# Optimization experiments

Measured on AMD Instinct MI355X. Metric: run time of the kernel, lower is better.

Reference implementation:

```python
"""One layer of a hybrid diffusion / flow-matching backbone over latent tokens with a context prefix.

Inputs:
  x     (BATCH, SEQ, D_MODEL)      noisy latent tokens on a flattened grid (row = t // GRID_W, col = t % GRID_W)
  c     (BATCH, D_MODEL)           per-sample conditioning vector (adaLN for latent tokens)
  ctx   (BATCH, CTX_LEN, D_MODEL)  context token sequence (un-noised prefix of the same trunk, no positions)
  c_ctx (D_MODEL,)                 learned constant conditioning vector for context tokens
  + per-layer weights stacked along a leading DEPTH axis.
Output: latent stream (BATCH, SEQ, D_MODEL).

Per layer:
  token-mixing sub-layer: adaLN-modulated RMSNorm -> ONE combined input projection whose columns are
    partitioned into [attention k | attention v | attention q | gMLP u | gMLP v | gate_attn | gate_gmlp];
    branch A: grouped-query attention, QK-RMSNorm, 2-D axial rotary on latent tokens, bidirectional,
              latent queries read all latent keys + all context keys in one softmax (128-query blocks);
    branch B: chunked gMLP spatial gating u * (W_s norm(v) + b), 128-token chunks, per head-group W_s;
    each branch projected to D_MODEL, merged by per-channel sigmoid gates, then one output projection,
    added to the residual with the adaLN gate.
  channel sub-layer: adaLN-modulated RMSNorm -> squared-ReLU MLP (4*D_MODEL) -> gated residual.
Context tokens use the same weights, modulated by c_ctx, and read only context tokens.
"""
import jax, jax.numpy as jnp
from jax import lax
import numpy as np

D_MODEL = 1024
BATCH = 4
SEQ = 8192
DEPTH = 1

GRID_W = 64
CTX_LEN = 256
HEAD_DIM = 64
N_Q_HEADS = 8
N_KV_HEADS = 2
Q_PER_KV = N_Q_HEADS // N_KV_HEADS
ATTN_WIDTH = N_Q_HEADS * HEAD_DIM
GM_GROUPS = 8
GM_GROUP_DIM = 64
GM_WIDTH = GM_GROUPS * GM_GROUP_DIM
CHUNK = 128
Q_BLOCK = 128
D_FF = 4 * D_MODEL
ROPE_THETA = 10000.0
ROT_AXIS_DIM = HEAD_DIM // 2
EPS = 1e-6
N_MOD = 6

K_W = N_KV_HEADS * HEAD_DIM
V_W = N_KV_HEADS * HEAD_DIM
KV_COLS = K_W + V_W
Q_W = ATTN_WIDTH
U_W = GM_WIDTH
VG_W = GM_WIDTH
GA_W = D_MODEL
GB_W = D_MODEL
D_IN = KV_COLS + Q_W + U_W + VG_W + GA_W + GB_W
REST_SPLITS = tuple(int(s) for s in np.cumsum([Q_W, U_W, VG_W, GA_W]))


def rmsnorm(x, g):
    xf = x.astype(jnp.float32)
    y = xf * lax.rsqrt(jnp.mean(xf * xf, axis=-1, keepdims=True) + EPS)
    return (y * g.astype(jnp.float32)).astype(x.dtype)


def modulate(x, g, shift, scale):
    return rmsnorm(x, g) * (1 + scale) + shift


def axial_rope_tables(n_tokens, dtype):
    rows = n_tokens // GRID_W
    row = jnp.repeat(jnp.arange(rows, dtype=jnp.float32), GRID_W)
    col = jnp.tile(jnp.arange(GRID_W, dtype=jnp.float32), rows)
    inv = ROPE_THETA ** (-jnp.arange(0, ROT_AXIS_DIM, 2, dtype=jnp.float32) / ROT_AXIS_DIM)
    ang = jnp.concatenate([row[:, None] * inv, col[:, None] * inv], axis=-1)
    return jnp.cos(ang).astype(dtype), jnp.sin(ang).astype(dtype)


def apply_rope(x, cos, sin):
    x1, x2 = x[..., :HEAD_DIM // 2], x[..., HEAD_DIM // 2:]
    return jnp.concatenate([x1 * cos - x2 * sin, x2 * cos + x1 * sin], axis=-1)


def q_heads(p):
    b, n, _ = p.shape
    return p.reshape(b, n, N_KV_HEADS, Q_PER_KV, HEAD_DIM).transpose(0, 2, 3, 1, 4)


def kv_heads(p):
    b, n, _ = p.shape
    return p.reshape(b, n, N_KV_HEADS, HEAD_DIM).transpose(0, 2, 1, 3)


def merge_heads(o):
    b, kv, g, n, d = o.shape
    return o.transpose(0, 3, 1, 2, 4).reshape(b, n, kv * g * d)


def attend(q, k, v):
    s = jnp.einsum('bkgqd,bknd->bkgqn', q, k, preferred_element_type=jnp.float32)
    p = jax.nn.softmax(s, axis=-1).astype(v.dtype)
    return jnp.einsum('bkgqn,bknd->bkgqd', p, v)


def attend_blocked(q, k, v):
    b, kv, g, n, d = q.shape
    nb = n // Q_BLOCK
    qb = jnp.moveaxis(q.reshape(b, kv, g, nb, Q_BLOCK, d), 3, 0)
    ob = lax.map(lambda blk: attend(blk, k, v), qb)
    return jnp.moveaxis(ob, 0, 3).reshape(b, kv, g, n, d)


def gmlp_spatial(u, v, gm_norm_g, gm_ws, gm_bs):
    b, n, _ = u.shape
    nc = n // CHUNK
    vg = v.reshape(b, nc, CHUNK, GM_GROUPS, GM_GROUP_DIM)
    vg = rmsnorm(vg, gm_norm_g)
    s = jnp.einsum('gpq,bnqgc->bnpgc', gm_ws.astype(vg.dtype), vg) + gm_bs.T[:, :, None].astype(vg.dtype)
    return u * s.reshape(b, n, GM_WIDTH)


def branch_merge(attn_o, gm_o, ga_logit, gb_logit, w_br_attn, w_br_gm, w_out):
    y = jax.nn.sigmoid(ga_logit) * (attn_o @ w_br_attn) + jax.nn.sigmoid(gb_logit) * (gm_o @ w_br_gm)
    return y @ w_out


def sq_relu_mlp(h, w1, w2):
    return jnp.square(jax.nn.relu(h @ w1)) @ w2


def setup_inputs(seed: int = 0) -> dict:
    key = jax.random.key(seed)
    ks = jax.random.split(key, 20)
    f32 = jnp.float32
    nrm = lambda k, shape, s: jax.random.normal(k, shape, f32) * s
    return {
        "x": nrm(ks[0], (BATCH, SEQ, D_MODEL), 1.0),
        "c": nrm(ks[1], (BATCH, D_MODEL), 1.0),
        "ctx": nrm(ks[2], (BATCH, CTX_LEN, D_MODEL), 1.0),
        "c_ctx": nrm(ks[3], (D_MODEL,), 1.0),
        "w_mod": nrm(ks[4], (DEPTH, D_MODEL, N_MOD * D_MODEL), 0.02),
        "b_mod": nrm(ks[5], (DEPTH, N_MOD * D_MODEL), 0.02),
        "norm1_g": 1.0 + nrm(ks[6], (DEPTH, D_MODEL), 0.02),
        "norm2_g": 1.0 + nrm(ks[7], (DEPTH, D_MODEL), 0.02),
        "w_in": nrm(ks[8], (DEPTH, D_MODEL, D_IN), D_MODEL ** -0.5),
        "q_norm_g": 1.0 + nrm(ks[9], (DEPTH, HEAD_DIM), 0.02),
        "k_norm_g": 1.0 + nrm(ks[10], (DEPTH, HEAD_DIM), 0.02),
        "gm_norm_g": 1.0 + nrm(ks[11], (DEPTH, GM_GROUPS, GM_GROUP_DIM), 0.02),
        "gm_ws": nrm(ks[12], (DEPTH, GM_GROUPS, CHUNK, CHUNK), CHUNK ** -0.5),
        "gm_bs": 1.0 + nrm(ks[13], (DEPTH, GM_GROUPS, CHUNK), 0.02),
        "w_br_attn": nrm(ks[14], (DEPTH, ATTN_WIDTH, D_MODEL), ATTN_WIDTH ** -0.5),
        "w_br_gm": nrm(ks[15], (DEPTH, GM_WIDTH, D_MODEL), GM_WIDTH ** -0.5),
        "w_out": nrm(ks[16], (DEPTH, D_MODEL, D_MODEL), D_MODEL ** -0.5),
        "w_ff1": nrm(ks[17], (DEPTH, D_MODEL, D_FF), D_MODEL ** -0.5),
        "w_ff2": nrm(ks[18], (DEPTH, D_FF, D_MODEL), D_FF ** -0.5),
    }


def reference(x, c, ctx, c_ctx, w_mod, b_mod, norm1_g, norm2_g, w_in, q_norm_g, k_norm_g,
              gm_norm_g, gm_ws, gm_bs, w_br_attn, w_br_gm, w_out, w_ff1, w_ff2):
    n_tok = x.shape[1]
    cos, sin = axial_rope_tables(n_tok, x.dtype)
    q_scale = HEAD_DIM ** -0.5
    ctx_s = ctx
    for l in range(DEPTH):
        more_layers = l + 1 < DEPTH
        mod_x = jax.nn.silu(c) @ w_mod[l] + b_mod[l]
        sh1, sc1, g1, sh2, sc2, g2 = jnp.split(mod_x[:, None, :], N_MOD, axis=-1)
        mod_c = jax.nn.silu(c_ctx) @ w_mod[l] + b_mod[l]
        sh1c, sc1c, g1c, sh2c, sc2c, g2c = jnp.split(mod_c, N_MOD, axis=-1)

        h_c = modulate(ctx_s, norm1_g[l], sh1c, sc1c)
        n_cols = D_IN if more_layers else KV_COLS
        p_c = h_c @ w_in[l][:, :n_cols]
        k_c = rmsnorm(kv_heads(p_c[..., :K_W]), k_norm_g[l])
        v_c = kv_heads(p_c[..., K_W:KV_COLS])

        h_x = modulate(x, norm1_g[l], sh1, sc1)
        p_x = h_x @ w_in[l]
        k_x = apply_rope(rmsnorm(kv_heads(p_x[..., :K_W]), k_norm_g[l]), cos, sin)
        v_x = kv_heads(p_x[..., K_W:KV_COLS])
        q_x, u_x, vg_x, ga_x, gb_x = jnp.split(p_x[..., KV_COLS:], REST_SPLITS, axis=-1)
        q_x = apply_rope(rmsnorm(q_heads(q_x), q_norm_g[l]), cos, sin) * q_scale
        k_all = jnp.concatenate([k_c, k_x], axis=2)
        v_all = jnp.concatenate([v_c, v_x], axis=2)
        attn_x = merge_heads(attend_blocked(q_x, k_all, v_all))
        gm_x = gmlp_spatial(jax.nn.gelu(u_x), jax.nn.gelu(vg_x), gm_norm_g[l], gm_ws[l], gm_bs[l])
        x = x + g1 * branch_merge(attn_x, gm_x, ga_x, gb_x, w_br_attn[l], w_br_gm[l], w_out[l])

        h2 = modulate(x, norm2_g[l], sh2, sc2)
        x = x + g2 * sq_relu_mlp(h2, w_ff1[l], w_ff2[l])

        if more_layers:
            q_c, u_c, vg_c, ga_c, gb_c = jnp.split(p_c[..., KV_COLS:], REST_SPLITS, axis=-1)
            q_c = rmsnorm(q_heads(q_c), q_norm_g[l]) * q_scale
            attn_c = merge_heads(attend(q_c, k_c, v_c))
            gm_c = gmlp_spatial(jax.nn.gelu(u_c), jax.nn.gelu(vg_c), gm_norm_g[l], gm_ws[l], gm_bs[l])
            ctx_s = ctx_s + g1c * branch_merge(attn_c, gm_c, ga_c, gb_c, w_br_attn[l], w_br_gm[l], w_out[l])
            h2c = modulate(ctx_s, norm2_g[l], sh2c, sc2c)
            ctx_s = ctx_s + g2c * sq_relu_mlp(h2c, w_ff1[l], w_ff2[l])
    return x
```

## Files before the change

kernel.hip:

```cpp
#include <hip/hip_runtime.h>
#include <cstdio>
#include <cstdint>

typedef unsigned short bf16_t;

constexpr int DM = 1024, BATCH = 4, SEQ = 8192, GRID_W = 64, CTX = 256, HD = 64, NQH = 8, NKVH = 2;
constexpr int MTOK = BATCH * SEQ;
constexpr int MCTX = BATCH * CTX;
constexpr int NKEY = CTX + SEQ;
constexpr int D_IN = 3840, D_FF = 4096, NMOD = 6 * DM;
constexpr int COL_K = 0, COL_V = 128, COL_Q = 256, COL_U = 768, COL_VG = 1280, COL_GA = 1792, COL_GB = 2816;
constexpr float EPS = 1e-6f;
constexpr float QSCALE_LOG2E = 0.125f * 1.4426950408889634f;

constexpr size_t MiB = 1u << 20;
constexpr size_t WS_CTL = 0;
constexpr size_t WS_MOD = 1 * MiB;
constexpr size_t WS_CVEC = WS_MOD + 128 * 1024;
constexpr size_t WS_ROPE = WS_CVEC + 64 * 1024;
constexpr size_t WS_WIN = 2 * MiB, WS_WM = 10 * MiB, WS_WOUT = 12 * MiB, WS_W1 = 14 * MiB, WS_W2 = 22 * MiB, WS_WS = 30 * MiB, WS_SSQ = 31 * MiB;
constexpr size_t WS_XN = 34 * MiB;
constexpr size_t WS_Y = WS_XN;
constexpr size_t WS_K = 100 * MiB, WS_V = 109 * MiB;
constexpr size_t WS_GA = 118 * MiB, WS_GB = 182 * MiB;
// ... 12 lines not shown
__device__ __forceinline__ float wave_sum(float v) {
#pragma unroll
    for (int o = 1; o < 64; o <<= 1) v += __shfl_xor(v, o);
    return v;
}


namespace pg8 {
#define PG8_LAS __attribute__((address_space(3)))
typedef short bf16x8 __attribute__((ext_vector_type(8)));
typedef float f32x4 __attribute__((ext_vector_type(4)));
typedef unsigned u32x4 __attribute__((ext_vector_type(4)));
typedef unsigned u32x2 __attribute__((ext_vector_type(2)));
typedef int v4i_t __attribute__((ext_vector_type(4)));
constexpr int BM = 256, BK = 64, HALF = 128, HTB = HALF * BK * 2  , STAGE_BYTES = 8 * HTB, NXCD = 8, WGM = 8;

__host__ __device__ __forceinline__ int lds_byte(int r, int c) { const int st = (r >> 4) * 2 + (c >> 5), rr = r & 15, cc = c & 31, ob = rr * 64 + cc * 2; return st * 1024 + (ob ^ (((ob >> 9) & 1) << 5)); }
__host__ __device__ __forceinline__ void stage_rc(int b, int& R, int& C) { const int st = b / 1024, sb = b % 1024, swz = sb ^ (((sb >> 9) & 1) << 5); R = (st >> 1) * 16 + swz / 64; C = (st & 1) * 32 + (swz % 64) / 2; }
__host__ __device__ __forceinline__ int perm32(int rho) { const int n = rho >> 4, i = rho & 15; return 8 * (i >> 2) + 4 * n + (i & 3); }

struct Unit { int pm, pn, ko, keep; long bofs; };
struct Gemm { const bf16_t* A; const bf16_t* Bt; int lda, ldb, K; };

struct TileOrder {
    int nM, nN, nwg;
    __device__ __forceinline__ void init(int nM_, int nN_) { nM = nM_; nN = nN_; nwg = nM * nN; }
    __device__ __forceinline__ void tile(int L, int& pm, int& pn) const {
        int wgid = L; { const int q = nwg / NXCD, r = nwg % NXCD, xcd = wgid % NXCD, off = wgid / NXCD; wgid = (xcd < r ? xcd * (q + 1) : r * (q + 1) + (xcd - r) * q) + off; }
        const int nig = WGM * nN, gid = wgid / nig, fm = gid * WGM, gsz = (nM - fm) < WGM ? (nM - fm) : WGM;
        pm = fm + ((wgid % nig) % gsz); pn = (wgid % nig) / gsz;
    }
};
struct OrderPlain {
    TileOrder T; int G, c, rev;
    __device__ __forceinline__ void init(int nM, int nN, int G_, int c_, int rev_ = 0) { T.init(nM, nN); G = G_; c = c_; rev = rev_; }
    __device__ __forceinline__ bool next(int i, Unit& u) const { const int nr = T.nwg / G; if (i >= nr) return false; const int L = (rev ? nr - 1 - i : i) * G + c; if (L >= T.nwg) return false; T.tile(L, u.pm, u.pn); u.ko = 0; u.keep = 0; u.bofs = 0; return true; }
};
struct OrderBatchB {
    TileOrder T; int G, c; long bstride;
    __device__ __forceinline__ void init(int nM, int nN, int G_, int c_, long bs) { T.init(nM, nN); G = G_; c = c_; bstride = bs; }
    __device__ __forceinline__ bool next(int i, Unit& u) const { const int L = i * G + c; if (L >= T.nwg) return false; T.tile(L, u.pm, u.pn); u.ko = 0; u.keep = 0; u.bofs = (long)(u.pm >> 5) * bstride; return true; }
};
struct OrderInProj {
    TileOrder T; int G, c;
    __device__ __forceinline__ void init(int G_, int c_) { T.init(128, 15); G = G_; c = c_; }
    __device__ __forceinline__ bool next(int i, Unit& u) const { const int L = i * G + c; u.ko = 0; u.keep = 0; u.bofs = 0;
        if (L < T.nwg) { T.tile(L, u.pm, u.pn); return true; } if (L < T.nwg + 4) { u.pm = 128 + (L - T.nwg); u.pn = 0; return true; } return false; }
};
#ifndef IN_F8_TILES
#define IN_F8_TILES 11
#endif
struct OrderInProjF8 {
    TileOrder T; int G, c;
    __device__ __forceinline__ void init(int G_, int c_) { T.init(128, IN_F8_TILES); G = G_; c = c_; }
    __device__ __forceinline__ bool next(int i, Unit& u) const { const int L = i * G + c; u.ko = 0; u.keep = 0; u.bofs = 0;
        if (L < T.nwg) { int j; T.tile(L, u.pm, j); u.pn = j < 3 ? j : j + 4; return true; } if (L < T.nwg + 4) { u.pm = 128 + (L - T.nwg); u.pn = 0; return true; } return false; }
};
struct OrderInProjBf {
    TileOrder T; int G, c;
    __device__ __forceinline__ void init(int G_, int c_) { T.init(128, 15 - IN_F8_TILES); G = G_; c = c_; }
    __device__ __forceinline__ bool next(int i, Unit& u) const { const int L = i * G + c; u.ko = 0; u.keep = 0; u.bofs = 0; if (L >= T.nwg) return false; int j; T.tile(L, u.pm, j); u.pn = 3 + j; return true; }
};
struct OrderMerge {
    TileOrder T; int G, c;
    __device__ __forceinline__ void init(int nM, int nN, int G_, int c_) { T.init(nM, nN); G = G_; c = c_; }
    __device__ __forceinline__ bool next(int i, Unit& u) const { const int L = (i >> 1) * G + c; if (L >= T.nwg) return false; T.tile(L, u.pm, u.pn); u.ko = (i & 1) * 512; u.keep = (i & 1) ^ 1; u.bofs = 0; return true; }
};

__device__ __forceinline__ unsigned cvt_pk_bf16(float lo, float hi) { unsigned r; asm volatile("v_cvt_pk_bf16_f32 %0, %1, %2" : "=v"(r) : "v"(lo), "v"(hi)); return r; }
__device__ __forceinline__ float bf_lo(unsigned w) { return __uint_as_float(w << 16); }
__device__ __forceinline__ float bf_hi(unsigned w) { return __uint_as_float(w & 0xffff0000u); }
__device__ __forceinline__ float fast_rcp(float x) { return __builtin_amdgcn_rcpf(x); }
__device__ __forceinline__ float gelu_fast(float x) { const float u = x * (0.7978845608028654f + 0.0356774081363001f * x * x); return x * fast_rcp(1.0f + __builtin_amdgcn_exp2f(-2.885390081777927f * u)); }
__device__ __forceinline__ float sigmoid_fast(float x) { return fast_rcp(1.0f + __builtin_amdgcn_exp2f(-1.4426950408889634f * x)); }


struct EpiInProj {
    static constexpr bool PERM = true, AFTER_DRAIN = false; static constexpr int NST = 16;
    bf16_t *Kb, *Vb, *Qb, *Ub, *VGb, *GAb, *GBb; const float *qg, *kg, *gmg, *rope; unsigned char *K8, *Q8, *V8T; int skip16;
    __device__ __forceinline__ void operator()(f32x4 (&acc)[2][2][4][2], const Unit& u, int wr, int wc, int fr, int fq) const {
        const bool ctx = u.pm >= 128;
        const int hh = 4 * u.pn + wc;
        const int dl = 8 * fq;
        f32x4 gv[2][2];
        const bool is_k = hh < 2, is_q = (hh >= 4 && hh < 12), is_vg = (hh >= 20 && hh < 28);
        if (is_k || is_q || is_vg) { const float* g = is_k ? kg : (is_q ? qg : gmg + (hh - 20) * 64);
#pragma unroll
            for (int bj = 0; bj < 2; ++bj)
#pragma unroll
                for (int n = 0; n < 2; ++n) gv[bj][n] = *(const f32x4*)(g + 32 * bj + dl + 4 * n); }
        else {
#pragma unroll
            for (int bj = 0; bj < 2; ++bj)
#pragma unroll
                for (int n = 0; n < 2; ++n) gv[bj][n] = (f32x4){1.f, 1.f, 1.f, 1.f}; }
        bf16_t* dbase; int pitch;
        if (hh < 2) { dbase = Kb + hh * 64; pitch = 128; } else if (hh < 4) { dbase = Vb + (hh - 2) * 64; pitch = 128; }
        else if (hh < 12) { dbase = Qb + (hh - 4) * 64; pitch = 512; } else if (hh < 20) { dbase = Ub + (hh - 12) * 64; pitch = 512; }
        else if (hh < 28) { dbase = VGb + (hh - 20) * 64; pitch = 512; } else { dbase = GAb + (u.pn - 7) * 128 + wc * 32; pitch = 1024; }
        const bool kv = hh < 4;
        const size_t rowbase = ctx ? (size_t)(u.pm - 128) * NKEY : (kv ? (size_t)(u.pm >> 5) * NKEY + CTX + (size_t)(u.pm & 31) * 256 : (size_t)u.pm * 256);
#pragma unroll
        for (int ai = 0; ai < 2; ++ai)
#pragma unroll
            for (int m = 0; m < 4; ++m) {
                const int rt = ai * HALF + wr * 64 + m * 16 + fr;
                f32x4 v[2][2];
#pragma unroll
                for (int bj = 0; bj < 2; ++bj)
#pragma unroll
                    for (int n = 0; n < 2; ++n) v[bj][n] = acc[ai][bj][m][n];
// ... 34 lines not shown
#pragma unroll
                        for (int bj = 0; bj < 2; ++bj)
#pragma unroll
                            for (int n = 0; n < 2; ++n) v[bj][n] = v[bj][n] * QSCALE_LOG2E;
                    }
                }
                if (is_k || is_q) {
                    unsigned char* p8 = (is_k ? K8 + hh * 64 + (rowbase + rt) * (size_t)128 : Q8 + (hh - 4) * 64 + (rowbase + rt) * (size_t)512) + dl;
#pragma unroll
                    for (int bj = 0; bj < 2; ++bj) { int lo = __builtin_amdgcn_cvt_pk_fp8_f32(v[bj][0][0], v[bj][0][1], 0, false); lo = __builtin_amdgcn_cvt_pk_fp8_f32(v[bj][0][2], v[bj][0][3], lo, true);
                        int hi2 = __builtin_amdgcn_cvt_pk_fp8_f32(v[bj][1][0], v[bj][1][1], 0, false); hi2 = __builtin_amdgcn_cvt_pk_fp8_f32(v[bj][1][2], v[bj][1][3], hi2, true);
                        u32x2 w8; w8.x = (unsigned)lo; w8.y = (unsigned)hi2; *(u32x2*)(p8 + 32 * bj) = w8; }
                }
                if (hh == 2 || hh == 3) {
                    const int kk = m * 16 + fr, p8 = 32 * ((kk >> 2) & 1) + (kk & 3) + 4 * ((kk & 31) >> 3) + 16 * (kk >> 5);
                    const size_t tile = (ctx ? (size_t)(u.pm - 128) * 264 : (size_t)(u.pm >> 5) * 264 + 4 + 4 * (u.pm & 31)) + (size_t)(hh - 2) * 132 + 2 * ai + wr;
                    unsigned char* vt = V8T + tile * 4096 + p8;
#pragma unroll
                    for (int bj = 0; bj < 2; ++bj)
#pragma unroll
                        for (int n = 0; n < 2; ++n) { const int w01 = __builtin_amdgcn_cvt_pk_fp8_f32(v[bj][n][0], v[bj][n][1], 0, false), w23 = __builtin_amdgcn_cvt_pk_fp8_f32(v[bj][n][2], v[bj][n][3], 0, false);
                            unsigned char* q = vt + (32 * bj + dl + 4 * n) * 64;
                            q[0] = (unsigned char)(w01 & 0xff); q[64] = (unsigned char)((w01 >> 8) & 0xff); q[128] = (unsigned char)(w23 & 0xff); q[192] = (unsigned char)((w23 >> 8) & 0xff); }
                }
                bf16_t* rowp = dbase + (rowbase + rt) * pitch + dl;
                if (!(skip16 && hh < 12))
#pragma unroll
                for (int bj = 0; bj < 2; ++bj) { u32x4 w; w.x = cvt_pk_bf16(v[bj][0][0], v[bj][0][1]); w.y = cvt_pk_bf16(v[bj][0][2], v[bj][0][3]); w.z = cvt_pk_bf16(v[bj][1][0], v[bj][1][1]); w.w = cvt_pk_bf16(v[bj][1][2], v[bj][1][3]);
                    *(u32x4*)(rowp + (hh >= 28 ? (GBb - GAb) * bj : 32 * bj)) = w; }
            }
    }
};
struct EpiMerge {
    static constexpr bool PERM = true, AFTER_DRAIN = false; static constexpr int NST = 0;
    const bf16_t *GAb, *GBb; bf16_t* Y;
    __device__ __forceinline__ void operator()(f32x4 (&acc)[2][2][4][2], const Unit& u, int wr, int wc, int fr, int fq) const {
        const int row0 = u.pm * BM + wr * 64 + fr, col0 = u.pn * BM + wc * 32 + 8 * fq;
#pragma unroll
        for (int ai = 0; ai < 2; ++ai) {
            u32x4 gb[4][2], ga[4][2];
#pragma unroll
            for (int m = 0; m < 4; ++m)
#pragma unroll
                for (int bj = 0; bj < 2; ++bj) { const size_t off = (size_t)(row0 + ai * HALF + m * 16) * 1024 + col0 + bj * HALF; if (u.keep) ga[m][bj] = *(const u32x4*)(GAb + off); else gb[m][bj] = *(const u32x4*)(GBb + off); }
            asm volatile("" ::: "memory");
#pragma unroll
            for (int m = 0; m < 4; ++m)
#pragma unroll
                for (int bj = 0; bj < 2; ++bj) { const size_t off = (size_t)(row0 + ai * HALF + m * 16) * 1024 + col0 + bj * HALF;
                    if (u.keep) {
#pragma unroll
                        for (int k = 0; k < 4; ++k) { const int n = k >> 1, e = (k & 1) * 2;
                            acc[ai][bj][m][n][e] *= bf_lo(ga[m][bj][k]); acc[ai][bj][m][n][e + 1] *= bf_hi(ga[m][bj][k]); }
                    } else { u32x4 w;
#pragma unroll
                        for (int k = 0; k < 4; ++k) { const int n = k >> 1, e = (k & 1) * 2; w[k] = cvt_pk_bf16(acc[ai][bj][m][n][e] * bf_lo(gb[m][bj][k]), acc[ai][bj][m][n][e + 1] * bf_hi(gb[m][bj][k])); }
                        *(u32x4*)(Y + off) = w; }
                }
            asm volatile("" ::: "memory");
        }
    }
};
struct EpiOutProj {
    static constexpr bool PERM = true, AFTER_DRAIN = false; static constexpr int NST = 16;
    const float* x; bf16_t* X1b; float* ssq; const float* mod;
    __device__ __forceinline__ void operator()(f32x4 (&acc)[2][2][4][2], const Unit& u, int wr, int wc, int fr, int fq) const {
        const int row0 = u.pm * BM + wr * 64 + fr, col0 = u.pn * BM + wc * 32 + 8 * fq;
        const float* mv = mod + (size_t)(u.pm >> 5) * NMOD;
        {
            f32x4 g1v[2][2];
#pragma unroll
            for (int bj = 0; bj < 2; ++bj)
#pragma unroll
                for (int n = 0; n < 2; ++n) g1v[bj][n] = *(const f32x4*)(mv + 2 * DM + col0 + bj * HALF + n * 4);
#pragma unroll
            for (int ai = 0; ai < 2; ++ai)
#pragma unroll
                for (int m = 0; m < 4; ++m)
#pragma unroll
                    for (int bj = 0; bj < 2; ++bj)
#pragma unroll
                        for (int n = 0; n < 2; ++n) acc[ai][bj][m][n] *= g1v[bj][n];
        }
        asm volatile("" ::: "memory");
#pragma unroll
        for (int ai = 0; ai < 2; ++ai) {
            f32x4 pre[4][2][2];
#pragma unroll
            for (int m = 0; m < 4; ++m)
#pragma unroll
                for (int bj = 0; bj < 2; ++bj)
#pragma unroll
                    for (int n = 0; n < 2; ++n) pre[m][bj][n] = *(const f32x4*)(x + (size_t)(row0 + ai * HALF + m * 16) * DM + col0 + bj * HALF + n * 4);
            asm volatile("" ::: "memory");
#pragma unroll
            for (int m = 0; m < 4; ++m) { const int r = row0 + ai * HALF + m * 16; bf16_t* op = X1b + (size_t)r * DM + col0; float s = 0.f;
#pragma unroll
                for (int bj = 0; bj < 2; ++bj) { const f32x4 a0 = pre[m][bj][0] + acc[ai][bj][m][0], a1 = pre[m][bj][1] + acc[ai][bj][m][1];
                    s += ((a0[0] * a0[0] + a0[1] * a0[1]) + (a0[2] * a0[2] + a0[3] * a0[3])) + ((a1[0] * a1[0] + a1[1] * a1[1]) + (a1[2] * a1[2] + a1[3] * a1[3]));
                    u32x4 w; w.x = cvt_pk_bf16(a0[0], a0[1]); w.y = cvt_pk_bf16(a0[2], a0[3]); w.z = cvt_pk_bf16(a1[0], a1[1]); w.w = cvt_pk_bf16(a1[2], a1[3]);
                    *(u32x4*)(op + bj * HALF) = w; }
                s += __shfl_xor(s, 16); s += __shfl_xor(s, 32);
                if (fq == 0) ssq[(size_t)r * 16 + u.pn * 4 + wc] = s; }
            asm volatile("" ::: "memory");
        }
    }
};
struct EpiFfnUp {
    static constexpr bool PERM = true, AFTER_DRAIN = false; static constexpr int NST = 16;
    bf16_t* H; const float* ssq; const float* cvec;
    __device__ __forceinline__ void operator()(f32x4 (&acc)[2][2][4][2], const Unit& u, int wr, int wc, int fr, int fq) const {
        const int row0 = u.pm * BM + wr * 64 + fr, col0 = u.pn * BM + wc * 32 + 8 * fq;
        const float* cv = cvec + (size_t)(u.pm >> 5) * D_FF + col0;
        f32x4 bv[2][2], pp[2][4];
#pragma unroll
        for (int ai = 0; ai < 2; ++ai)
#pragma unroll
            for (int m = 0; m < 4; ++m) pp[ai][m] = *(const f32x4*)(ssq + (size_t)(row0 + ai * HALF + m * 16) * 16 + 4 * fq);
#pragma unroll
        for (int bj = 0; bj < 2; ++bj)
#pragma unroll
            for (int n = 0; n < 2; ++n) bv[bj][n] = *(const f32x4*)(cv + bj * HALF + 4 * n);
        asm volatile("" ::: "memory");
#pragma unroll
        for (int ai = 0; ai < 2; ++ai)
#pragma unroll
            for (int m = 0; m < 4; ++m) { const int r = row0 + ai * HALF + m * 16;
                const f32x4 p = pp[ai][m]; float s = (p[0] + p[1]) + (p[2] + p[3]);
                s += __shfl_xor(s, 16); s += __shfl_xor(s, 32);
                const float rstd = __builtin_amdgcn_rsqf(s * (1.0f / DM) + EPS);
                bf16_t* rowp = H + (size_t)r * D_FF + col0;
#pragma unroll
                for (int bj = 0; bj < 2; ++bj) { f32x4 v0 = acc[ai][bj][m][0] * rstd + bv[bj][0], v1 = acc[ai][bj][m][1] * rstd + bv[bj][1];
#pragma unroll
                    for (int e = 0; e < 4; ++e) { const float a = fmaxf(v0[e], 0.f), b = fmaxf(v1[e], 0.f); v0[e] = a * a; v1[e] = b * b; }
                    u32x4 w; w.x = cvt_pk_bf16(v0[0], v0[1]); w.y = cvt_pk_bf16(v0[2], v0[3]); w.z = cvt_pk_bf16(v1[0], v1[1]); w.w = cvt_pk_bf16(v1[2], v1[3]);
                    *(u32x4*)(rowp + bj * HALF) = w; } }
    }
};
struct EpiFfnDown {
    static constexpr bool PERM = true, AFTER_DRAIN = false; static constexpr int NST = 32;
    float* out; const bf16_t* X1b; const float* mod;
    __device__ __forceinline__ void operator()(f32x4 (&acc)[2][2][4][2], const Unit& u, int wr, int wc, int fr, int fq) const {
        const int row0 = u.pm * BM + wr * 64 + fr, col0 = u.pn * BM + wc * 32 + 8 * fq;
        const float* mv = mod + (size_t)(u.pm >> 5) * NMOD + 5 * DM;
        f32x4 g2v[2][2];
#pragma unroll
        for (int bj = 0; bj < 2; ++bj)
#pragma unroll
            for (int n = 0; n < 2; ++n) g2v[bj][n] = *(const f32x4*)(mv + col0 + bj * HALF + n * 4);
        u32x4 pre[2][4][2];
#pragma unroll
        for (int ai = 0; ai < 2; ++ai)
#pragma unroll
            for (int m = 0; m < 4; ++m)
#pragma unroll
                for (int bj = 0; bj < 2; ++bj) pre[ai][m][bj] = *(const u32x4*)(X1b + (size_t)(row0 + ai * HALF + m * 16) * DM + col0 + bj * HALF);
        asm volatile("" ::: "memory");
#pragma unroll
        for (int ai = 0; ai < 2; ++ai)
#pragma unroll
            for (int m = 0; m < 4; ++m) { float* op = out + (size_t)(row0 + ai * HALF + m * 16) * DM + col0;
#pragma unroll
                for (int bj = 0; bj < 2; ++bj) { const u32x4 p = pre[ai][m][bj];
                    const f32x4 r0 = (f32x4){bf_lo(p[0]), bf_hi(p[0]), bf_lo(p[1]), bf_hi(p[1])}, r1 = (f32x4){bf_lo(p[2]), bf_hi(p[2]), bf_lo(p[3]), bf_hi(p[3])};
                    *(f32x4*)(op + bj * HALF) = r0 + g2v[bj][0] * acc[ai][bj][m][0]; *(f32x4*)(op + bj * HALF + 4) = r1 + g2v[bj][1] * acc[ai][bj][m][1]; } }
    }
};

template <class Epi, class Sched, bool ALIGN_EPI, bool F8 = false>
__device__ __forceinline__ void gemm_phase(PG8_LAS unsigned char* lds, const Gemm g, const Sched& S, const Epi& E) {
    int tid_ = threadIdx.x; asm volatile("" : "+v"(tid_));
    const int tid = tid_, wid = __builtin_amdgcn_readfirstlane(tid >> 6), lane = tid & 63, wr = wid >> 2, wc = wid & 3, fr = lane & 15, fq = lane >> 4;
    const int nt = g.K / BK;
    unsigned voffA[2], voffB[2];
#pragma unroll
    for (int i = 0; i < 2; ++i) { int R, C; stage_rc(tid * 16 + i * 8192, R, C); const int Rb = Epi::PERM ? ((R & ~31) + perm32(R & 31)) : R;
        voffA[i] = (unsigned)(R * g.lda + C) * 2u; voffB[i] = (unsigned)(Rb * g.ldb + C) * 2u; }
    const size_t kstep = (size_t)(BK * 2);
    const size_t hstepA = (size_t)HALF * g.lda * 2, hstepB = (size_t)HALF * g.ldb * 2;
    const size_t tstepA = 2 * hstepA, tstepB = 2 * hstepB;
    const unsigned ldsw = (unsigned)wid * 1024u;
    const int aoff = lds_byte(wr * 64 + fr, fq * 8), boff = lds_byte(wc * 32 + fr, fq * 8);
#define PG8_SA(b, h) (((b) * 2 + (h)) * HTB)
#define PG8_SB(b, h) ((4 + (b) * 2 + (h)) * HTB)
#define PG8_STAGE(bufoff, gbase, voff) do { _Pragma("unroll") for (int _i = 0; _i < 2; ++_i) \
        __builtin_amdgcn_global_load_lds((const unsigned*)((const char*)(gbase) + (voff)[_i]), (PG8_LAS unsigned*)(lds + (bufoff) + ldsw + _i * 8192), 16, 0, 0); } while (0)
#define PG8_LDA(dst, b, h) do { _Pragma("unroll") for (int m = 0; m < 4; ++m) _Pragma("unroll") for (int k = 0; k < 2; ++k) dst[m][k] = *(const PG8_LAS bf16x8*)(lds + PG8_SA(b, h) + aoff + m * 2048 + k * 1024); } while (0)
#define PG8_LDB(dst, b, h) do { _Pragma("unroll") for (int n = 0; n < 2; ++n) _Pragma("unroll") for (int k = 0; k < 2; ++k) dst[n][k] = *(const PG8_LAS bf16x8*)(lds + PG8_SB(b, h) + boff + n * 2048 + k * 1024); } while (0)
#define PG8_CAT(x0, x1) __builtin_shufflevector(__builtin_bit_cast(v4i_t, x0), __builtin_bit_cast(v4i_t, x1), 0, 1, 2, 3, 4, 5, 6, 7)
#define PG8_MMA(ai, bj, At, Bt) do { __builtin_amdgcn_s_setprio(1); \
        if constexpr (F8) { _Pragma("unroll") for (int m = 0; m < 4; ++m) _Pragma("unroll") for (int n = 0; n < 2; ++n) \
            asm volatile("v_mfma_f32_16x16x128_f8f6f4 %0, %1, %2, %0" : "+v"(acc[ai][bj][m][n]) : "v"(PG8_CAT(Bt[n][0], Bt[n][1])), "v"(PG8_CAT(At[m][0], At[m][1]))); }   \
        else { _Pragma("unroll") for (int m = 0; m < 4; ++m) _Pragma("unroll") for (int n = 0; n < 2; ++n) _Pragma("unroll") for (int k = 0; k < 2; ++k) \
            acc[ai][bj][m][n] = __builtin_amdgcn_mfma_f32_16x16x32_bf16(Bt[n][k], At[m][k], acc[ai][bj][m][n], 0, 0, 0); } \
        __builtin_amdgcn_s_setprio(0); } while (0)
#define PG8_WAIT_V(n) asm volatile("s_waitcnt vmcnt(" #n ")" ::: "memory")
#define PG8_WAIT_L(n) asm volatile("s_waitcnt lgkmcnt(" #n ")" ::: "memory")
#define PG8_BAR __builtin_amdgcn_s_barrier()
#define PG8_SCHED __builtin_amdgcn_sched_barrier(0)
    Unit cur, nxt; int ui = 0;
    if (!S.next(0, cur)) return;
    f32x4 acc[2][2][4][2];
#pragma unroll
    for (int a = 0; a < 2; ++a)
#pragma unroll
        for (int b = 0; b < 2; ++b)
#pragma unroll
            for (int m = 0; m < 4; ++m)
#pragma unroll
                for (int n = 0; n < 2; ++n) acc[a][b][m][n] = (f32x4){0.f, 0.f, 0.f, 0.f};
    bf16x8 At[4][2], B0[2][2], B1[2][2];
    const char* cA = (const char*)g.A + (size_t)cur.pm * tstepA + (size_t)cur.ko * 2; const char* cB = (const char*)g.Bt + (size_t)cur.pn * tstepB + (size_t)cur.ko * 2 + cur.bofs;
    PG8_STAGE(PG8_SB(0, 0), cB, voffB); PG8_STAGE(PG8_SB(0, 1), cB + hstepB, voffB); PG8_STAGE(PG8_SA(0, 0), cA, voffA); PG8_STAGE(PG8_SA(0, 1), cA + hstepA, voffA);
    if (wr == 1) PG8_BAR;
    PG8_WAIT_V(2); PG8_BAR;
    PG8_STAGE(PG8_SB(1, 0), cB + kstep, voffB); PG8_STAGE(PG8_SA(1, 0), cA + kstep, voffA); PG8_STAGE(PG8_SB(1, 1), cB + hstepB + kstep, voffB);
    PG8_WAIT_V(6); PG8_BAR;
    for (;;) {
        const bool has_next = S.next(ui + 1, nxt);
        const char* nA = has_next ? (const char*)g.A + (size_t)nxt.pm * tstepA + (size_t)nxt.ko * 2 : cA; const char* nB = has_next ? (const char*)g.Bt + (size_t)nxt.pn * tstepB + (size_t)nxt.ko * 2 + nxt.bofs : cB;
#define PG8_WAITR(PRE) do { if (PRE) { if constexpr (Epi::NST >= 32) PG8_WAIT_V(40); else if constexpr (Epi::NST >= 16) PG8_WAIT_V(24); else PG8_WAIT_V(8); } else PG8_WAIT_V(8); } while (0)
#define PG8_ITER(t, PRE) do { \
            const bool last = ((t) == nt - 2); \
            const char* a1 = cA + (size_t)((t) + 1) * kstep; \
            const char* a2 = last ? nA : cA + (size_t)((t) + 2) * kstep; const char* b2 = last ? nB : cB + (size_t)((t) + 2) * kstep; \
            const char* a3 = a2 + kstep; const char* b3 = b2 + kstep; \
              \
            PG8_LDB(B0, 0, 0); PG8_LDB(B1, 0, 1); PG8_SCHED; PG8_LDA(At, 0, 0); if (!(PRE)) PG8_STAGE(PG8_SA(1, 1), a1 + hstepA, voffA); \
            PG8_WAITR(PRE); PG8_WAIT_L(0); PG8_BAR; PG8_MMA(0, 0, At, B0); PG8_MMA(0, 1, At, B1); PG8_BAR; PG8_SCHED; \
              \
            PG8_LDA(At, 0, 1); PG8_STAGE(PG8_SB(0, 0), b2, voffB); PG8_STAGE(PG8_SB(0, 1), b2 + hstepB, voffB); PG8_STAGE(PG8_SA(0, 0), a2, voffA); \
            PG8_WAITR(PRE); PG8_WAIT_L(0); PG8_BAR; PG8_MMA(1, 0, At, B0); PG8_MMA(1, 1, At, B1); PG8_BAR; PG8_SCHED; \
              \
            PG8_LDB(B0, 1, 0); PG8_LDB(B1, 1, 1); PG8_SCHED; PG8_LDA(At, 1, 0); PG8_STAGE(PG8_SA(0, 1), a2 + hstepA, voffA); \
            PG8_WAITR(PRE); PG8_WAIT_L(0); PG8_BAR; PG8_MMA(0, 0, At, B0); PG8_MMA(0, 1, At, B1); PG8_BAR; PG8_SCHED; \
              \
            PG8_LDA(At, 1, 1); PG8_STAGE(PG8_SB(1, 0), b3, voffB); PG8_STAGE(PG8_SB(1, 1), b3 + hstepB, voffB); PG8_STAGE(PG8_SA(1, 0), a3, voffA); \
            PG8_WAIT_V(8); PG8_WAIT_L(0); PG8_BAR; PG8_MMA(1, 0, At, B0); PG8_MMA(1, 1, At, B1); PG8_BAR; PG8_SCHED; \
        } while (0)
        constexpr bool RELAX = ALIGN_EPI && Epi::NST > 0;
#pragma unroll 1
        for (int t = 0; t < nt; t += 2) { const bool pre = RELAX && ui > 0 && t == 0; PG8_ITER(t, pre); }
        if constexpr (ALIGN_EPI) { if (wr == 0) PG8_BAR; }
        if (RELAX && has_next) PG8_STAGE(PG8_SA(1, 1), nA + kstep + hstepA, voffA);
        if constexpr (F8) asm volatile("s_nop 15\n\ts_nop 7" ::: "memory");
        { int fr_e = fr, fq_e = fq; asm volatile("" : "+v"(fr_e), "+v"(fq_e));
          E(acc, cur, wr, wc, fr_e, fq_e); }
        if (!has_next) break;
        if (!cur.keep) {
#pragma unroll
            for (int a = 0; a < 2; ++a)
#pragma unroll
                for (int b = 0; b < 2; ++b)
#pragma unroll
                    for (int m = 0; m < 4; ++m)
#pragma unroll
                        for (int n = 0; n < 2; ++n) acc[a][b][m][n] = (f32x4){0.f, 0.f, 0.f, 0.f};
        }
        cur = nxt; cA = nA; cB = nB; ++ui;
        if constexpr (ALIGN_EPI) { if (wr == 1) PG8_BAR; }
    }
    PG8_WAIT_V(0);
    if constexpr (!ALIGN_EPI) { if (wr == 0) PG8_BAR; }
    PG8_BAR;
#undef PG8_SA
#undef PG8_SB
#undef PG8_STAGE
#undef PG8_LDA
#undef PG8_LDB
#undef PG8_MMA
#undef PG8_ITER
#undef PG8_WAITR
#undef PG8_CAT
#undef PG8_WAIT_V
#undef PG8_WAIT_L
#undef PG8_BAR
#undef PG8_SCHED
}
}
#include <hip/hip_bf16.h>
#include <cmath>
namespace attn_body {
using bf16=__hip_bfloat16;
using bf16x8=__attribute__((ext_vector_type(8)))short;
using s16x4=__attribute__((ext_vector_type(4)))short;
using f32x16=__attribute__((ext_vector_type(16)))float;
using u32x4=__attribute__((ext_vector_type(4)))unsigned;
constexpr int SEQ=8192,D=64,QP=512,KP=128,OP=1024,NKEYS=8448;
constexpr int NW=8,QBLK=32,QB=QBLK*NW,KVBLK=64,NQB=SEQ/QB;
constexpr int ATTN_UNIT_ROWS=QB;
__device__ __forceinline__ int crow(int r,int hi){return (r&3)+8*(r>>2)+4*hi;}
#define SBAR() __builtin_amdgcn_sched_barrier(0)
__device__ __forceinline__ void cmask(f32x16&p0,f32x16&p1,int jb,int qrel,int hi){
  const float NEG=-INFINITY; int kb=64*jb+4*hi;
  #pragma unroll
  for(int r=0;r<16;++r){int kv=kb+(r&3)+8*(r>>2); if(kv>qrel)p0[r]=NEG; if(kv+32>qrel)p1[r]=NEG;}
}

constexpr int NSLOT=3, SLOTB=8192;
constexpr int LDS_K=0, LDS_V=NSLOT*SLOTB, LDS_WS=2*NSLOT*SLOTB, LDS_OST=LDS_WS+NW*64*4, LDS_BYTES=LDS_OST+NW*4096;
constexpr float C2=0.125f*1.4426950408889634f;
__device__ __forceinline__ void glds16(const void*gsrc,unsigned lds_dst){unsigned keep;
  asm volatile("s_mov_b32 %0, m0\n\ts_mov_b32 m0, %2\n\ts_nop 0\n\tglobal_load_lds_dwordx4 %1, off\n\ts_mov_b32 m0, %0":"=&s"(keep):"v"(gsrc),"s"(lds_dst):"memory");}
__device__ __forceinline__ float max3f(float a,float b,float c){float r;asm("v_max3_f32 %0, %1, %2, %3":"=v"(r):"v"(a),"v"(b),"v"(c));return r;}
__device__ __forceinline__ float max2f(float a,float b){float r;asm("v_max_f32_e32 %0, %1, %2":"=v"(r):"v"(a),"v"(b));return r;}
// ... 752 lines not shown
            for (;;) {
                __syncthreads();
                if (tid == 0) MISC[16] = __hip_atomic_fetch_add(gq, 1u, __ATOMIC_RELAXED, __HIP_MEMORY_SCOPE_AGENT);
                __syncthreads();
                const int ch = (int)MISC[16];
                if (ch >= MTOK / 128) break;
                gmlp_unit(ch, wave, Ub, VGb, Wsb, gm_bs, AG, L + RING_OFF + wave * 16384, lane);
            }
        }
#ifdef ABL_PROBE
        { attn_body::AttnUnit pu; if (S.next(0, pu)) attn_body::attn_unit<8, true, ABL_PROBE>(pu.b, pu.h, pu.qb, AT.Q, AT.K, AT.V, (attn_body::bf16*)XN2, (char*)lds + RING_OFF); }
#endif
    }
    SEAM(3);
    if (IN(4)) {
        pg8::Gemm g{AG, Wm_t, DM, DM, 512}; pg8::OrderMerge S; S.init(MTOK / 256, DM / 256, G, bx);
        pg8::EpiMerge E{GAb, GBb, Y};
        pg8::gemm_phase<pg8::EpiMerge, pg8::OrderMerge, true>(L + RING_OFF, g, S, E);
    }
    SEAM(4);
    if (IN(5)) {
        pg8::Gemm g{Y, Wout_t, DM, DM, DM}; pg8::OrderPlain S; S.init(MTOK / 256, DM / 256, G, bx);
        pg8::EpiOutProj E{x, XN2, ssq, mod};
        pg8::gemm_phase<pg8::EpiOutProj, pg8::OrderPlain, true>(L + RING_OFF, g, S, E);
    }
    SEAM(5);
    if (IN(6)) {
        pg8::Gemm g{XN2, W1s, DM, DM, DM}; pg8::OrderBatchB S; S.init(MTOK / 256, D_FF / 256, G, bx, (long)D_FF * DM * 2);
        pg8::EpiFfnUp E{HM, ssq, cvec};
        pg8::gemm_phase<pg8::EpiFfnUp, pg8::OrderBatchB, true>(L + RING_OFF, g, S, E);
    }
    SEAM(6);
    if (IN(7)) {
        pg8::Gemm g{HM, W2_t, D_FF, D_FF, D_FF}; pg8::OrderPlain S; S.init(MTOK / 256, DM / 256, G, bx, 1);
        pg8::EpiFfnDown E{out, XN2, mod};
        pg8::gemm_phase<pg8::EpiFfnDown, pg8::OrderPlain, true>(L + RING_OFF, g, S, E);
    }
#undef IN
#undef SEAM
}

extern "C" void kernel_launch(void* const* d_in, const int* in_sizes, int n_in, void* d_out, int out_size, void* d_ws, size_t ws_size, hipStream_t stream) {
    if (n_in != 19 || in_sizes[0] != MTOK * DM || out_size != MTOK * DM || ws_size < WS_END) { fprintf(stderr, "kernel_launch: unexpected shapes (n_in %d, in0 %d, out %d, ws %zu)\n", n_in, n_in > 0 ? in_sizes[0] : -1, out_size, ws_size); return; }
    static int grid = 0;
    if (grid == 0) {
        int dev = 0, cus = 0, per_cu = 0;
        if (hipGetDevice(&dev) != hipSuccess || hipDeviceGetAttribute(&cus, hipDeviceAttributeMultiprocessorCount, dev) != hipSuccess) { fprintf(stderr, "kernel_launch: device query failed\n"); grid = -1; return; }
        if (hipFuncSetAttribute((const void*)mega_fwd, hipFuncAttributeMaxDynamicSharedMemorySize, LDS_BYTES) != hipSuccess) { fprintf(stderr, "kernel_launch: hipFuncSetAttribute failed\n"); grid = -1; return; }
        if (hipOccupancyMaxActiveBlocksPerMultiprocessor(&per_cu, (const void*)mega_fwd, NWAVES * 64, LDS_BYTES) != hipSuccess || per_cu < 1) fprintf(stderr, "kernel_launch: occupancy query reports %d blocks per CU\n", per_cu);
        (void)hipGetLastError();
        grid = cus;
    }
    if (grid < 0) return;
    Args a{};
    for (int i = 0; i < 19; ++i) a.in[i] = (const float*)d_in[i];
    a.out = (float*)d_out; a.ws = (unsigned char*)d_ws;
    (void)hipMemsetAsync((char*)d_ws + WS_CTL, 0, CTL_ZERO_BYTES, stream);
    a.ph_lo = 0; a.ph_hi = NPHASE;
    hipLaunchKernelGGL(mega_fwd, dim3(grid), dim3(NWAVES * 64), LDS_BYTES, stream, a);
}
```

Baseline: 1.284 ms.

## Tile-major FFN hidden layout, zero-init first MMA, inline-asm LDS loads

The FFN-up epilogue now writes the hidden activation in 256x256 tile-contiguous blocks, and the FFN-down GEMM reads A through a new tiled-address path (TA) with lda 256. Accumulators are no longer zeroed in a loop for schedules that do not keep partial sums; the first k-step instead uses MMAs with a zero C operand. Global-to-LDS staging switches from the builtin to inline asm that sets m0 by hand. The NST-based relaxed vmcnt waits and the prefetch across the epilogue are removed and replaced by a uniform wait, which may cut overlap between the epilogue and the next tile's loads.

```diff
diff --git a/kernel.hip b/kernel.hip
--- a/kernel.hip
+++ b/kernel.hip
@@ -68,16 +68,19 @@
     }
 };
 struct OrderPlain {
+    static constexpr bool KEEPS = false;
     TileOrder T; int G, c, rev;
     __device__ __forceinline__ void init(int nM, int nN, int G_, int c_, int rev_ = 0) { T.init(nM, nN); G = G_; c = c_; rev = rev_; }
     __device__ __forceinline__ bool next(int i, Unit& u) const { const int nr = T.nwg / G; if (i >= nr) return false; const int L = (rev ? nr - 1 - i : i) * G + c; if (L >= T.nwg) return false; T.tile(L, u.pm, u.pn); u.ko = 0; u.keep = 0; u.bofs = 0; return true; }
 };
 struct OrderBatchB {
+    static constexpr bool KEEPS = false;
     TileOrder T; int G, c; long bstride;
     __device__ __forceinline__ void init(int nM, int nN, int G_, int c_, long bs) { T.init(nM, nN); G = G_; c = c_; bstride = bs; }
     __device__ __forceinline__ bool next(int i, Unit& u) const { const int L = i * G + c; if (L >= T.nwg) return false; T.tile(L, u.pm, u.pn); u.ko = 0; u.keep = 0; u.bofs = (long)(u.pm >> 5) * bstride; return true; }
 };
 struct OrderInProj {
+    static constexpr bool KEEPS = false;
     TileOrder T; int G, c;
     __device__ __forceinline__ void init(int G_, int c_) { T.init(128, 15); G = G_; c = c_; }
     __device__ __forceinline__ bool next(int i, Unit& u) const { const int L = i * G + c; u.ko = 0; u.keep = 0; u.bofs = 0;
@@ -87,17 +90,20 @@
 #define IN_F8_TILES 11
 #endif
 struct OrderInProjF8 {
+    static constexpr bool KEEPS = false;
     TileOrder T; int G, c;
     __device__ __forceinline__ void init(int G_, int c_) { T.init(128, IN_F8_TILES); G = G_; c = c_; }
     __device__ __forceinline__ bool next(int i, Unit& u) const { const int L = i * G + c; u.ko = 0; u.keep = 0; u.bofs = 0;
         if (L < T.nwg) { int j; T.tile(L, u.pm, j); u.pn = j < 3 ? j : j + 4; return true; } if (L < T.nwg + 4) { u.pm = 128 + (L - T.nwg); u.pn = 0; return true; } return false; }
 };
 struct OrderInProjBf {
+    static constexpr bool KEEPS = false;
     TileOrder T; int G, c;
     __device__ __forceinline__ void init(int G_, int c_) { T.init(128, 15 - IN_F8_TILES); G = G_; c = c_; }
     __device__ __forceinline__ bool next(int i, Unit& u) const { const int L = i * G + c; u.ko = 0; u.keep = 0; u.bofs = 0; if (L >= T.nwg) return false; int j; T.tile(L, u.pm, j); u.pn = 3 + j; return true; }
 };
 struct OrderMerge {
+    static constexpr bool KEEPS = true;
     TileOrder T; int G, c;
     __device__ __forceinline__ void init(int nM, int nN, int G_, int c_) { T.init(nM, nN); G = G_; c = c_; }
     __device__ __forceinline__ bool next(int i, Unit& u) const { const int L = (i >> 1) * G + c; if (L >= T.nwg) return false; T.tile(L, u.pm, u.pn); u.ko = (i & 1) * 512; u.keep = (i & 1) ^ 1; u.bofs = 0; return true; }
@@ -112,7 +118,7 @@
 
 
 struct EpiInProj {
-    static constexpr bool PERM = true, AFTER_DRAIN = false; static constexpr int NST = 16;
+    static constexpr bool PERM = true, AFTER_DRAIN = false;
     bf16_t *Kb, *Vb, *Qb, *Ub, *VGb, *GAb, *GBb; const float *qg, *kg, *gmg, *rope; unsigned char *K8, *Q8, *V8T; int skip16;
     __device__ __forceinline__ void operator()(f32x4 (&acc)[2][2][4][2], const Unit& u, int wr, int wc, int fr, int fq) const {
         const bool ctx = u.pm >= 128;
@@ -213,7 +219,7 @@
     }
 };
 struct EpiMerge {
-    static constexpr bool PERM = true, AFTER_DRAIN = false; static constexpr int NST = 0;
+    static constexpr bool PERM = true, AFTER_DRAIN = false;
     const bf16_t *GAb, *GBb; bf16_t* Y;
     __device__ __forceinline__ void operator()(f32x4 (&acc)[2][2][4][2], const Unit& u, int wr, int wc, int fr, int fq) const {
         const int row0 = u.pm * BM + wr * 64 + fr, col0 = u.pn * BM + wc * 32 + 8 * fq;
@@ -243,7 +249,7 @@
     }
 };
 struct EpiOutProj {
-    static constexpr bool PERM = true, AFTER_DRAIN = false; static constexpr int NST = 16;
+    static constexpr bool PERM = true, AFTER_DRAIN = false;
     const float* x; bf16_t* X1b; float* ssq; const float* mod;
     __device__ __forceinline__ void operator()(f32x4 (&acc)[2][2][4][2], const Unit& u, int wr, int wc, int fr, int fq) const {
         const int row0 = u.pm * BM + wr * 64 + fr, col0 = u.pn * BM + wc * 32 + 8 * fq;
@@ -288,7 +294,7 @@
     }
 };
 struct EpiFfnUp {
-    static constexpr bool PERM = true, AFTER_DRAIN = false; static constexpr int NST = 16;
+    static constexpr bool PERM = true, AFTER_DRAIN = false;
     bf16_t* H; const float* ssq; const float* cvec;
     __device__ __forceinline__ void operator()(f32x4 (&acc)[2][2][4][2], const Unit& u, int wr, int wc, int fr, int fq) const {
         const int row0 = u.pm * BM + wr * 64 + fr, col0 = u.pn * BM + wc * 32 + 8 * fq;
@@ -310,7 +316,7 @@
                 const f32x4 p = pp[ai][m]; float s = (p[0] + p[1]) + (p[2] + p[3]);
                 s += __shfl_xor(s, 16); s += __shfl_xor(s, 32);
                 const float rstd = __builtin_amdgcn_rsqf(s * (1.0f / DM) + EPS);
-                bf16_t* rowp = H + (size_t)r * D_FF + col0;
+                bf16_t* rowp = H + ((size_t)(u.pm * (D_FF / 256) + u.pn) * 65536) + (size_t)(r - u.pm * BM) * 256 + (col0 - u.pn * BM);
 #pragma unroll
                 for (int bj = 0; bj < 2; ++bj) { f32x4 v0 = acc[ai][bj][m][0] * rstd + bv[bj][0], v1 = acc[ai][bj][m][1] * rstd + bv[bj][1];
 #pragma unroll
@@ -320,7 +326,7 @@
     }
 };
 struct EpiFfnDown {
-    static constexpr bool PERM = true, AFTER_DRAIN = false; static constexpr int NST = 32;
+    static constexpr bool PERM = true, AFTER_DRAIN = false;
     float* out; const bf16_t* X1b; const float* mod;
     __device__ __forceinline__ void operator()(f32x4 (&acc)[2][2][4][2], const Unit& u, int wr, int wc, int fr, int fq) const {
         const int row0 = u.pm * BM + wr * 64 + fr, col0 = u.pn * BM + wc * 32 + 8 * fq;
@@ -349,24 +355,27 @@
     }
 };
 
-template <class Epi, class Sched, bool ALIGN_EPI, bool F8 = false>
+template <class Epi, class Sched, bool ALIGN_EPI, bool F8 = false, bool TA = false>
 __device__ __forceinline__ void gemm_phase(PG8_LAS unsigned char* lds, const Gemm g, const Sched& S, const Epi& E) {
     int tid_ = threadIdx.x; asm volatile("" : "+v"(tid_));
     const int tid = tid_, wid = __builtin_amdgcn_readfirstlane(tid >> 6), lane = tid & 63, wr = wid >> 2, wc = wid & 3, fr = lane & 15, fq = lane >> 4;
     const int nt = g.K / BK;
+    constexpr bool ZEROC = !Sched::KEEPS;
     unsigned voffA[2], voffB[2];
 #pragma unroll
     for (int i = 0; i < 2; ++i) { int R, C; stage_rc(tid * 16 + i * 8192, R, C); const int Rb = Epi::PERM ? ((R & ~31) + perm32(R & 31)) : R;
         voffA[i] = (unsigned)(R * g.lda + C) * 2u; voffB[i] = (unsigned)(Rb * g.ldb + C) * 2u; }
     const size_t kstep = (size_t)(BK * 2);
     const size_t hstepA = (size_t)HALF * g.lda * 2, hstepB = (size_t)HALF * g.ldb * 2;
-    const size_t tstepA = 2 * hstepA, tstepB = 2 * hstepB;
+    const size_t tstepA = TA ? (size_t)(g.K / 256) * 131072 : 2 * hstepA, tstepB = 2 * hstepB;
+#define PG8_KOFFA(t) (TA ? (size_t)((t) >> 2) * 131072 + (size_t)((t) & 3) * kstep : (size_t)(t) * kstep)
     const unsigned ldsw = (unsigned)wid * 1024u;
     const int aoff = lds_byte(wr * 64 + fr, fq * 8), boff = lds_byte(wc * 32 + fr, fq * 8);
 #define PG8_SA(b, h) (((b) * 2 + (h)) * HTB)
 #define PG8_SB(b, h) ((4 + (b) * 2 + (h)) * HTB)
-#define PG8_STAGE(bufoff, gbase, voff) do { _Pragma("unroll") for (int _i = 0; _i < 2; ++_i) \
-        __builtin_amdgcn_global_load_lds((const unsigned*)((const char*)(gbase) + (voff)[_i]), (PG8_LAS unsigned*)(lds + (bufoff) + ldsw + _i * 8192), 16, 0, 0); } while (0)
+#define PG8_STAGE(bufoff, gbase, voff) do { _Pragma("unroll") for (int _i = 0; _i < 2; ++_i) { unsigned keep_; \
+        asm volatile("s_mov_b32 %0, m0\n\ts_mov_b32 m0, %3\n\ts_nop 0\n\tglobal_load_lds_dwordx4 %1, %2\n\ts_mov_b32 m0, %0" \
+            : "=&s"(keep_) : "v"((voff)[_i]), "s"((const char*)(gbase)), "s"((unsigned)(size_t)(lds + (bufoff) + ldsw + _i * 8192)) : "memory"); } } while (0)
 #define PG8_LDA(dst, b, h) do { _Pragma("unroll") for (int m = 0; m < 4; ++m) _Pragma("unroll") for (int k = 0; k < 2; ++k) dst[m][k] = *(const PG8_LAS bf16x8*)(lds + PG8_SA(b, h) + aoff + m * 2048 + k * 1024); } while (0)
 #define PG8_LDB(dst, b, h) do { _Pragma("unroll") for (int n = 0; n < 2; ++n) _Pragma("unroll") for (int k = 0; k < 2; ++k) dst[n][k] = *(const PG8_LAS bf16x8*)(lds + PG8_SB(b, h) + boff + n * 2048 + k * 1024); } while (0)
 #define PG8_CAT(x0, x1) __builtin_shufflevector(__builtin_bit_cast(v4i_t, x0), __builtin_bit_cast(v4i_t, x1), 0, 1, 2, 3, 4, 5, 6, 7)
@@ -376,6 +385,13 @@
         else { _Pragma("unroll") for (int m = 0; m < 4; ++m) _Pragma("unroll") for (int n = 0; n < 2; ++n) _Pragma("unroll") for (int k = 0; k < 2; ++k) \
             acc[ai][bj][m][n] = __builtin_amdgcn_mfma_f32_16x16x32_bf16(Bt[n][k], At[m][k], acc[ai][bj][m][n], 0, 0, 0); } \
         __builtin_amdgcn_s_setprio(0); } while (0)
+#define PG8_MMA_Z(ai, bj, At, Bt) do { __builtin_amdgcn_s_setprio(1); \
+        if constexpr (F8) { _Pragma("unroll") for (int m = 0; m < 4; ++m) _Pragma("unroll") for (int n = 0; n < 2; ++n) \
+            asm volatile("v_mfma_f32_16x16x128_f8f6f4 %0, %1, %2, 0" : "=&v"(acc[ai][bj][m][n]) : "v"(PG8_CAT(Bt[n][0], Bt[n][1])), "v"(PG8_CAT(At[m][0], At[m][1]))); } \
+        else { _Pragma("unroll") for (int m = 0; m < 4; ++m) _Pragma("unroll") for (int n = 0; n < 2; ++n) { \
+            acc[ai][bj][m][n] = __builtin_amdgcn_mfma_f32_16x16x32_bf16(Bt[n][0], At[m][0], (f32x4){0.f, 0.f, 0.f, 0.f}, 0, 0, 0); \
+            acc[ai][bj][m][n] = __builtin_amdgcn_mfma_f32_16x16x32_bf16(Bt[n][1], At[m][1], acc[ai][bj][m][n], 0, 0, 0); } } \
+        __builtin_amdgcn_s_setprio(0); } while (0)
 #define PG8_WAIT_V(n) asm volatile("s_waitcnt vmcnt(" #n ")" ::: "memory")
 #define PG8_WAIT_L(n) asm volatile("s_waitcnt lgkmcnt(" #n ")" ::: "memory")
 #define PG8_BAR __builtin_amdgcn_s_barrier()
@@ -383,6 +399,7 @@
     Unit cur, nxt; int ui = 0;
     if (!S.next(0, cur)) return;
     f32x4 acc[2][2][4][2];
+    if constexpr (!ZEROC) {
 #pragma unroll
     for (int a = 0; a < 2; ++a)
 #pragma unroll
@@ -391,6 +408,7 @@
             for (int m = 0; m < 4; ++m)
 #pragma unroll
                 for (int n = 0; n < 2; ++n) acc[a][b][m][n] = (f32x4){0.f, 0.f, 0.f, 0.f};
+    }
     bf16x8 At[4][2], B0[2][2], B1[2][2];
     const char* cA = (const char*)g.A + (size_t)cur.pm * tstepA + (size_t)cur.ko * 2; const char* cB = (const char*)g.Bt + (size_t)cur.pn * tstepB + (size_t)cur.ko * 2 + cur.bofs;
     PG8_STAGE(PG8_SB(0, 0), cB, voffB); PG8_STAGE(PG8_SB(0, 1), cB + hstepB, voffB); PG8_STAGE(PG8_SA(0, 0), cA, voffA); PG8_STAGE(PG8_SA(0, 1), cA + hstepA, voffA);
@@ -401,35 +419,30 @@
     for (;;) {
         const bool has_next = S.next(ui + 1, nxt);
         const char* nA = has_next ? (const char*)g.A + (size_t)nxt.pm * tstepA + (size_t)nxt.ko * 2 : cA; const char* nB = has_next ? (const char*)g.Bt + (size_t)nxt.pn * tstepB + (size_t)nxt.ko * 2 + nxt.bofs : cB;
-#define PG8_WAITR(PRE) do { if (PRE) { if constexpr (Epi::NST >= 32) PG8_WAIT_V(40); else if constexpr (Epi::NST >= 16) PG8_WAIT_V(24); else PG8_WAIT_V(8); } else PG8_WAIT_V(8); } while (0)
-#define PG8_ITER(t, PRE) do { \
+#define PG8_ITER(t, ZF) do { \
             const bool last = ((t) == nt - 2); \
-            const char* a1 = cA + (size_t)((t) + 1) * kstep; \
-            const char* a2 = last ? nA : cA + (size_t)((t) + 2) * kstep; const char* b2 = last ? nB : cB + (size_t)((t) + 2) * kstep; \
+            const char* a1 = cA + PG8_KOFFA((t) + 1); \
+            const char* a2 = last ? nA : cA + PG8_KOFFA((t) + 2); const char* b2 = last ? nB : cB + (size_t)((t) + 2) * kstep; \
             const char* a3 = a2 + kstep; const char* b3 = b2 + kstep; \
-              \
-            PG8_LDB(B0, 0, 0); PG8_LDB(B1, 0, 1); PG8_SCHED; PG8_LDA(At, 0, 0); if (!(PRE)) PG8_STAGE(PG8_SA(1, 1), a1 + hstepA, voffA); \
-            PG8_WAITR(PRE); PG8_WAIT_L(0); PG8_BAR; PG8_MMA(0, 0, At, B0); PG8_MMA(0, 1, At, B1); PG8_BAR; PG8_SCHED; \
-              \
+            PG8_LDB(B0, 0, 0); PG8_LDB(B1, 0, 1); PG8_SCHED; PG8_LDA(At, 0, 0); PG8_STAGE(PG8_SA(1, 1), a1 + hstepA, voffA); \
+            PG8_WAIT_V(8); PG8_WAIT_L(0); PG8_BAR; if constexpr (ZF) { PG8_MMA_Z(0, 0, At, B0); PG8_MMA_Z(0, 1, At, B1); } else { PG8_MMA(0, 0, At, B0); PG8_MMA(0, 1, At, B1); } PG8_BAR; PG8_SCHED; \
             PG8_LDA(At, 0, 1); PG8_STAGE(PG8_SB(0, 0), b2, voffB); PG8_STAGE(PG8_SB(0, 1), b2 + hstepB, voffB); PG8_STAGE(PG8_SA(0, 0), a2, voffA); \
-            PG8_WAITR(PRE); PG8_WAIT_L(0); PG8_BAR; PG8_MMA(1, 0, At, B0); PG8_MMA(1, 1, At, B1); PG8_BAR; PG8_SCHED; \
-              \
+            PG8_WAIT_V(8); PG8_WAIT_L(0); PG8_BAR; if constexpr (ZF) { PG8_MMA_Z(1, 0, At, B0); PG8_MMA_Z(1, 1, At, B1); } else { PG8_MMA(1, 0, At, B0); PG8_MMA(1, 1, At, B1); } PG8_BAR; PG8_SCHED; \
             PG8_LDB(B0, 1, 0); PG8_LDB(B1, 1, 1); PG8_SCHED; PG8_LDA(At, 1, 0); PG8_STAGE(PG8_SA(0, 1), a2 + hstepA, voffA); \
-            PG8_WAITR(PRE); PG8_WAIT_L(0); PG8_BAR; PG8_MMA(0, 0, At, B0); PG8_MMA(0, 1, At, B1); PG8_BAR; PG8_SCHED; \
-              \
+            PG8_WAIT_V(8); PG8_WAIT_L(0); PG8_BAR; PG8_MMA(0, 0, At, B0); PG8_MMA(0, 1, At, B1); PG8_BAR; PG8_SCHED; \
             PG8_LDA(At, 1, 1); PG8_STAGE(PG8_SB(1, 0), b3, voffB); PG8_STAGE(PG8_SB(1, 1), b3 + hstepB, voffB); PG8_STAGE(PG8_SA(1, 0), a3, voffA); \
             PG8_WAIT_V(8); PG8_WAIT_L(0); PG8_BAR; PG8_MMA(1, 0, At, B0); PG8_MMA(1, 1, At, B1); PG8_BAR; PG8_SCHED; \
         } while (0)
-        constexpr bool RELAX = ALIGN_EPI && Epi::NST > 0;
+        int t = 0;
+        if constexpr (ZEROC) { PG8_ITER(0, true); t = 2; }
 #pragma unroll 1
-        for (int t = 0; t < nt; t += 2) { const bool pre = RELAX && ui > 0 && t == 0; PG8_ITER(t, pre); }
+        for (; t < nt; t += 2) PG8_ITER(t, false);
         if constexpr (ALIGN_EPI) { if (wr == 0) PG8_BAR; }
-        if (RELAX && has_next) PG8_STAGE(PG8_SA(1, 1), nA + kstep + hstepA, voffA);
         if constexpr (F8) asm volatile("s_nop 15\n\ts_nop 7" ::: "memory");
         { int fr_e = fr, fq_e = fq; asm volatile("" : "+v"(fr_e), "+v"(fq_e));
           E(acc, cur, wr, wc, fr_e, fq_e); }
         if (!has_next) break;
-        if (!cur.keep) {
+        if (!ZEROC && !cur.keep) {
 #pragma unroll
             for (int a = 0; a < 2; ++a)
 #pragma unroll
@@ -451,8 +464,9 @@
 #undef PG8_LDA
 #undef PG8_LDB
 #undef PG8_MMA
+#undef PG8_MMA_Z
+#undef PG8_KOFFA
 #undef PG8_ITER
-#undef PG8_WAITR
 #undef PG8_CAT
 #undef PG8_WAIT_V
 #undef PG8_WAIT_L
@@ -1271,9 +1285,9 @@
     }
     SEAM(6);
     if (IN(7)) {
-        pg8::Gemm g{HM, W2_t, D_FF, D_FF, D_FF}; pg8::OrderPlain S; S.init(MTOK / 256, DM / 256, G, bx, 1);
+        pg8::Gemm g{HM, W2_t, 256, D_FF, D_FF}; pg8::OrderPlain S; S.init(MTOK / 256, DM / 256, G, bx, 1);
         pg8::EpiFfnDown E{out, XN2, mod};
-        pg8::gemm_phase<pg8::EpiFfnDown, pg8::OrderPlain, true>(L + RING_OFF, g, S, E);
+        pg8::gemm_phase<pg8::EpiFfnDown, pg8::OrderPlain, true, false, true>(L + RING_OFF, g, S, E);
     }
 #undef IN
 #undef SEAM
```

Result: no change. 1.262 ms (-1.7%).
